# Kernel optimization log

Hardware: AMD Instinct MI355X
Metric: run time of the kernel (lower is better)

## Reference

```python
import jax, jax.numpy as jnp
from jax import lax
import numpy as np

D_MODEL = 4096
BATCH = 32
SEQ = 256
DEPTH = 2
DEC_BATCH = 8
DEC_SEQ = 1024
PAST_LEN = 512

GRID_W = 64
HEAD_DIM = 128
A_Q_HEADS = D_MODEL // (2 * HEAD_DIM)
A_KV_HEADS = A_Q_HEADS // 4
A_GROUPS = A_Q_HEADS // A_KV_HEADS
A_HALF_WIN = 128
A_BLOCK = 128
B_HEADS = D_MODEL // (2 * HEAD_DIM)
B_WIN_ROWS = 8
B_WIN_COLS = 16
A_WIDTH = A_Q_HEADS * HEAD_DIM
A_KV_WIDTH = A_KV_HEADS * HEAD_DIM
B_WIDTH = B_HEADS * HEAD_DIM
MIX_WIDTH = A_WIDTH + B_WIDTH
ATTN_SPLITS = (A_WIDTH, A_KV_WIDTH, A_KV_WIDTH, B_WIDTH, B_WIDTH, B_WIDTH, MIX_WIDTH)
ATTN_IN_WIDTH = sum(ATTN_SPLITS)
POOL_WINDOWS = (2, 4, 8, 16)
N_POOL_GROUPS = 4
POOL_WIDTH = D_MODEL
POOL_GROUP = POOL_WIDTH // N_POOL_GROUPS
ROPE_BASE = 10000.0
NORM_EPS = 1e-6
NEG_INF = -1e30
N_ATTN_LAYERS = (DEPTH + 1) // 2
N_POOL_LAYERS = DEPTH // 2


F32 = jnp.float32


def rmsnorm(x, g):
    xf = x.astype(F32)
    y = xf * lax.rsqrt(jnp.mean(xf * xf, axis=-1, keepdims=True) + NORM_EPS) * g.astype(F32)
    return y.astype(x.dtype)


def split_cols(a, widths):
    idx = [int(i) for i in np.cumsum(widths)[:-1]]
    return jnp.split(a, idx, axis=-1)


def axial_rope(n):
    t = jnp.arange(n)
    quarter = HEAD_DIM // 4
    inv_freq = ROPE_BASE ** (-jnp.arange(quarter, dtype=F32) / quarter)
    ang_r = (t // GRID_W).astype(F32)[:, None] * inv_freq
    ang_c = (t % GRID_W).astype(F32)[:, None] * inv_freq
    ang = jnp.concatenate([ang_r, ang_r, ang_c, ang_c], axis=-1)
    return jnp.cos(ang), jnp.sin(ang)


def apply_rope(x, cos, sin):
    quarter = HEAD_DIM // 4
    xr = x.reshape(x.shape[:-1] + (2, 2, quarter))
    rot = jnp.stack([-xr[..., 1, :], xr[..., 0, :]], axis=-2).reshape(x.shape)
    out = x.astype(F32) * cos[None, :, None, :] + rot.astype(F32) * sin[None, :, None, :]
    return out.astype(x.dtype)


def dense_attention(q, k, v, sink):
    b, n, hq, _ = q.shape
    kv = k.shape[2]
    g = hq // kv
    qg = q.reshape(b, n, kv, g, HEAD_DIM)
    s = jnp.einsum('bqkgd,bjkd->bkgqj', qg, k).astype(F32) * (HEAD_DIM ** -0.5)
    if sink is not None:
        s_sink = jnp.broadcast_to(sink.astype(F32).reshape(kv, g, 1, 1), s.shape[:-1] + (1,))
        s = jnp.concatenate([s, s_sink], axis=-1)
    p = jax.nn.softmax(s, axis=-1)[..., :n].astype(v.dtype)
    o = jnp.einsum('bkgqj,bjkd->bqkgd', p, v)
    return o.reshape(b, n, hq * HEAD_DIM)


def window_attention(q, k, v, ck, cv, sink):
    b, n = q.shape[:2]
    nb = n // A_BLOCK
    ctx_len = ck.shape[1]
    span = 3 * A_BLOCK
    scale = HEAD_DIM ** -0.5

    def band(t):
        tp = jnp.pad(t, ((0, 0), (A_BLOCK, A_BLOCK), (0, 0), (0, 0)))
        tp = tp.reshape(b, nb + 2, A_BLOCK, A_KV_HEADS, HEAD_DIM)
        return jnp.concatenate([tp[:, :nb], tp[:, 1:nb + 1], tp[:, 2:]], axis=2)

    kb, vb = band(k), band(v)
    qb = q.reshape(b, nb, A_BLOCK, A_KV_HEADS, A_GROUPS, HEAD_DIM)
    s_win = jnp.einsum('bnqkgd,bnjkd->bkgnqj', qb, kb).astype(F32) * scale
    qpos = jnp.arange(n).reshape(nb, A_BLOCK)
    kpos = jnp.arange(nb)[:, None] * A_BLOCK - A_BLOCK + jnp.arange(span)[None, :]
    valid = ((jnp.abs(qpos[:, :, None] - kpos[:, None, :]) <= A_HALF_WIN)
             & (kpos[:, None, :] >= 0) & (kpos[:, None, :] < n))
    s_win = jnp.where(valid, s_win, NEG_INF)
    s_ctx = jnp.einsum('bnqkgd,bjkd->bkgnqj', qb, ck).astype(F32) * scale
    s_sink = jnp.broadcast_to(sink.astype(F32).reshape(A_KV_HEADS, A_GROUPS, 1, 1, 1),
                              s_win.shape[:-1] + (1,))
    p = jax.nn.softmax(jnp.concatenate([s_win, s_ctx, s_sink], axis=-1), axis=-1)
    p_win = p[..., :span].astype(v.dtype)
    p_ctx = p[..., span:span + ctx_len].astype(v.dtype)
    o = (jnp.einsum('bkgnqj,bnjkd->bnqkgd', p_win, vb)
         + jnp.einsum('bkgnqj,bjkd->bnqkgd', p_ctx, cv))
    return o.reshape(b, n, A_Q_HEADS * HEAD_DIM)


def neighbourhood_attention(q, k, v, ck, cv, rpb):
    b, n = q.shape[:2]
    rows = n // GRID_W
    wr = min(B_WIN_ROWS, rows)
    kw = wr * GRID_W
    scale = HEAD_DIM ** -0.5
    r = jnp.arange(rows)
    row_start = jnp.clip(r - wr // 2, 0, rows - wr)
    row_idx = row_start[:, None] + jnp.arange(wr)[None, :]

    def gather_rows(t):
        tg = t.reshape(b, rows, GRID_W, B_HEADS, HEAD_DIM)[:, row_idx]
        return tg.reshape(b, rows, kw, B_HEADS, HEAD_DIM)

    kg, vg = gather_rows(k), gather_rows(v)
    qg = q.reshape(b, rows, GRID_W, B_HEADS, HEAD_DIM)
    s_nb = jnp.einsum('brchd,brjhd->bhrcj', qg, kg).astype(F32) * scale
    col = jnp.arange(GRID_W)
    col_start = jnp.clip(col - B_WIN_COLS // 2, 0, GRID_W - B_WIN_COLS)
    key_col = jnp.broadcast_to(col, (wr, GRID_W)).reshape(kw)
    key_row = jnp.repeat(row_idx, GRID_W, axis=1)
    col_ok = ((key_col[None, :] >= col_start[:, None])
              & (key_col[None, :] < col_start[:, None] + B_WIN_COLS))
    dr = jnp.clip(key_row - r[:, None] + B_WIN_ROWS - 1, 0, 2 * B_WIN_ROWS - 2)
    dc = jnp.clip(key_col[None, :] - col[:, None] + B_WIN_COLS - 1, 0, 2 * B_WIN_COLS - 2)
    bias = rpb[:, dr[:, None, :], dc[None, :, :]].astype(F32)
    s_nb = jnp.where(col_ok[None, None, None], s_nb + bias[None], NEG_INF)
    s_ctx = jnp.einsum('brchd,bjhd->bhrcj', qg, ck).astype(F32) * scale
    p = jax.nn.softmax(jnp.concatenate([s_nb, s_ctx], axis=-1), axis=-1)
    p_nb = p[..., :kw].astype(v.dtype)
    p_ctx = p[..., kw:].astype(v.dtype)
    o = (jnp.einsum('bhrcj,brjhd->brchd', p_nb, vg)
         + jnp.einsum('bhrcj,bjhd->brchd', p_ctx, cv))
    return o.reshape(b, n, B_HEADS * HEAD_DIM)


def attn_project(h, w_in):
    b, n = h.shape[:2]
    qa, ka, va, qb, kb, vb, gate = split_cols(h @ w_in, ATTN_SPLITS)
    heads = lambda t, nh: t.reshape(b, n, nh, HEAD_DIM)
    return (heads(qa, A_Q_HEADS), heads(ka, A_KV_HEADS), heads(va, A_KV_HEADS),
            heads(qb, B_HEADS), heads(kb, B_HEADS), heads(vb, B_HEADS), gate)


def attn_layer_context(h, w_in, sink, w_out):
    qa, ka, va, qb, kb, vb, gate = attn_project(h, w_in)
    oa = dense_attention(qa, ka, va, sink)
    ob = dense_attention(qb, kb, vb, None)
    o = jnp.concatenate([oa, ob], axis=-1) * jax.nn.silu(gate)
    return o @ w_out, ka, va, kb, vb


def attn_layer_latent(h, w_in, sink, rpb, w_out, ck_a, cv_a, ck_b, cv_b):
    qa, ka, va, qb, kb, vb, gate = attn_project(h, w_in)
    cos, sin = axial_rope(h.shape[1])
    qa = apply_rope(qa, cos, sin)
    ka = apply_rope(ka, cos, sin)
    oa = window_attention(qa, ka, va, ck_a, cv_a, sink)
    ob = neighbourhood_attention(qb, kb, vb, ck_b, cv_b, rpb)
    o = jnp.concatenate([oa, ob], axis=-1) * jax.nn.silu(gate)
    return o @ w_out


def pool_mixer(h, w_in, w_grp, scale, w_out):
    b, n = h.shape[:2]
    u, gate = jnp.split(h @ w_in, 2, axis=-1)
    ug = u.reshape(b, n, N_POOL_GROUPS, POOL_GROUP)
    cs = jnp.concatenate([jnp.zeros((b, 1, N_POOL_GROUPS, POOL_GROUP), F32),
                          jnp.cumsum(ug.astype(F32), axis=1)], axis=1)
    half = jnp.array(POOL_WINDOWS, dtype=jnp.int32) // 2
    t = jnp.arange(n)[:, None]
    lo = jnp.clip(t - half[None, :], 0, n)
    hi = jnp.clip(t + half[None, :], 0, n)
    gi = jnp.arange(N_POOL_GROUPS)[None, :]
    mean = (cs[:, hi, gi] - cs[:, lo, gi]) / (hi - lo).astype(F32)[None, :, :, None]
    pooled = mean.astype(u.dtype) - ug
    y = jnp.einsum('bngc,gcd->bngd', pooled, w_grp).reshape(b, n, POOL_WIDTH) * scale
    return (y * jax.nn.silu(gate)) @ w_out


def setup_inputs(seed: int = 0) -> dict:
    key = jax.random.key(seed)
    ks = jax.random.split(key, 20)
    nrm = lambda k, shape, s: jax.random.normal(k, shape, F32) * s
    d = D_MODEL
    return {
        'x_prompt': nrm(ks[0], (BATCH, SEQ, d), 1.0),
        'x_sample': nrm(ks[1], (DEC_BATCH, DEC_SEQ, d), 1.0),
        'c': nrm(ks[2], (DEC_BATCH, d), 1.0),
        'cache_a_k': nrm(ks[3], (DEC_BATCH, N_ATTN_LAYERS, PAST_LEN, A_KV_HEADS, HEAD_DIM), 1.0),
        'cache_a_v': nrm(ks[4], (DEC_BATCH, N_ATTN_LAYERS, PAST_LEN, A_KV_HEADS, HEAD_DIM), 1.0),
        'cache_b_k': nrm(ks[5], (DEC_BATCH, N_ATTN_LAYERS, PAST_LEN, B_HEADS, HEAD_DIM), 1.0),
        'cache_b_v': nrm(ks[6], (DEC_BATCH, N_ATTN_LAYERS, PAST_LEN, B_HEADS, HEAD_DIM), 1.0),
        'c_ctx': nrm(ks[7], (d,), 1.0),
        'w_ada': nrm(ks[8], (DEPTH, d, 3 * d), 0.5 * d ** -0.5),
        'b_ada': nrm(ks[9], (DEPTH, 3 * d), 0.02),
        'norm_g': 1.0 + nrm(ks[10], (DEPTH, d), 0.02),
        'w_in_attn': nrm(ks[11], (N_ATTN_LAYERS, d, ATTN_IN_WIDTH), d ** -0.5),
        'a_sink': nrm(ks[12], (N_ATTN_LAYERS, A_Q_HEADS), 0.5),
        'b_rpb': nrm(ks[13], (N_ATTN_LAYERS, B_HEADS, 2 * B_WIN_ROWS - 1, 2 * B_WIN_COLS - 1), 0.1),
        'w_out_attn': nrm(ks[14], (N_ATTN_LAYERS, MIX_WIDTH, d), MIX_WIDTH ** -0.5),
        'w_in_pool': nrm(ks[15], (N_POOL_LAYERS, d, 2 * POOL_WIDTH), d ** -0.5),
        'w_grp_pool': nrm(ks[16], (N_POOL_LAYERS, N_POOL_GROUPS, POOL_GROUP, POOL_GROUP), POOL_GROUP ** -0.5),
        'pool_scale': 1.0 + nrm(ks[17], (N_POOL_LAYERS, POOL_WIDTH), 0.02),
        'w_out_pool': nrm(ks[18], (N_POOL_LAYERS, POOL_WIDTH, d), POOL_WIDTH ** -0.5),
        'final_g': 1.0 + nrm(ks[19], (d,), 0.02),
    }

# ... rest of the reference not shown
```

## Files before the change

### kernel.hip

```cpp
#include <hip/hip_runtime.h>
#include <cstdio>
#include <cstdint>

#ifndef MK_N_LAUNCHES
#define MK_N_LAUNCHES 1
#endif

namespace pg8 {
#define PG8_LAS __attribute__((address_space(3)))
typedef unsigned short bf16_t;
typedef short bf16x8 __attribute__((ext_vector_type(8)));
typedef float f32x4 __attribute__((ext_vector_type(4)));
typedef unsigned u32x4 __attribute__((ext_vector_type(4)));
typedef int i32x4 __attribute__((ext_vector_type(4)));
typedef int i32x8 __attribute__((ext_vector_type(8)));
constexpr int BM = 256, BK = 64, HALF = 128, HTB = HALF * BK * 2  , STAGE_BYTES = 8 * HTB, NXCD = 8, WGM = 4;

__host__ __device__ __forceinline__ int lds_byte(int r, int c) { const int st = (r >> 4) * 2 + (c >> 5), rr = r & 15, cc = c & 31, ob = rr * 64 + cc * 2; return st * 1024 + (ob ^ (((ob >> 9) & 1) << 5)); }
__host__ __device__ __forceinline__ void stage_rc(int b, int& R, int& C) { const int st = b / 1024, sb = b % 1024, swz = sb ^ (((sb >> 9) & 1) << 5); R = (st >> 1) * 16 + swz / 64; C = (st & 1) * 32 + (swz % 64) / 2; }
__host__ __device__ __forceinline__ int perm32(int rho) { const int n = rho >> 4, i = rho & 15; return 8 * (i >> 2) + 4 * n + (i & 3); }

struct Unit { int pm, pn; };
struct Gemm { const bf16_t* A; const bf16_t* Bt; int M, N, K, lda, ldb, agrp, bgrp; };

struct StaticOrder {
    int nM, nN, nwg, G, c;
    __host__ __device__ void init(int M, int N, int G_, int c_) { nM = M / BM; nN = N / BM; nwg = nM * nN; G = G_; c = c_; }
    __host__ __device__ bool next(int i, Unit& u) const {
        const long L = (long)i * G + c; if (L >= nwg) return false;
        if (nM % 16 == 0 && nN % 2 == 0) {
            const int xcd = (int)(L % NXCD), off = (int)(L / NXCD), xr = xcd >> 1, xc = xcd & 1, nh = nN >> 1, sg = off / (4 * nh), r = off % (4 * nh);
            u.pm = (nM >> 2) * xr + 4 * sg + (r & 3); u.pn = xc * nh + (r >> 2); return true;
        }
        int wgid = (int)L; { const int q = nwg / NXCD, r = nwg % NXCD, xcd = wgid % NXCD, off = wgid / NXCD; wgid = (xcd < r ? xcd * (q + 1) : r * (q + 1) + (xcd - r) * q) + off; }
        const int nig = WGM * nN, gid = wgid / nig, fm = gid * WGM, gsz = (nM - fm) < WGM ? (nM - fm) : WGM;
        u.pm = fm + ((wgid % nig) % gsz); u.pn = (wgid % nig) / gsz; return true;
    }
    __device__ __forceinline__ void a_ready(const Unit&) const {}
    __device__ __forceinline__ void done(const Unit&) const {}
};

struct MixedOrder {
    StaticOrder L, C; int G, c;
    __host__ __device__ void init(int G_, int c_) { G = G_; c = c_; L.init(8192, 13312, 1, 0); C.init(8192, 8192, 1, 0); }
    __host__ __device__ bool next(int i, Unit& u) const {
        int idx;
        if (G == 256) { if (i < 9) idx = i * 256 + c; else if (c < 128 && i < 12) idx = 2304 + (i - 9) * 128 + c; else return false; }
        else idx = i * G + c;
        if (idx < L.nwg) { L.next(idx, u); u.pm += 32; return true; }
        const int j = idx - L.nwg; if (j >= C.nwg) return false;
        C.next(j, u); u.pn = u.pn < 8 ? u.pn : (u.pn < 16 ? u.pn + 4 : u.pn + 20); return true;
    }
    __device__ __forceinline__ void a_ready(const Unit&) const {}
    __device__ __forceinline__ void done(const Unit&) const {}
};
__device__ __forceinline__ unsigned cvt_pk_bf16(float lo, float hi) { unsigned r; asm volatile("v_cvt_pk_bf16_f32 %0, %1, %2" : "=v"(r) : "v"(lo), "v"(hi)); return r; }
__device__ __forceinline__ float bf_lo(unsigned w) { return __uint_as_float(w << 16); }
__device__ __forceinline__ float bf_hi(unsigned w) { return __uint_as_float(w & 0xffff0000u); }
__device__ __forceinline__ float silu_f(float x) { return x * __builtin_amdgcn_rcpf(1.0f + __builtin_amdgcn_exp2f(-1.4426950408889634f * x)); }

struct EpiBf16 {
    static constexpr bool PERM = true, AFTER_DRAIN = false;
    bf16_t* O; int ldc; size_t bst; float mul;
    __device__ __forceinline__ void operator()(const f32x4 (&acc)[2][2][4][2], const Unit& u, int wr, int wc, int fr, int fq) const {
        const int row0 = u.pm * BM + wr * 64 + fr, col0 = wc * 32 + 8 * fq;
        bf16_t* Ot = O + (size_t)(2 * u.pn) * bst + col0;
#pragma unroll
        for (int ai = 0; ai < 2; ++ai)
#pragma unroll
            for (int m = 0; m < 4; ++m) { bf16_t* rowp = Ot + (size_t)(row0 + ai * HALF + m * 16) * ldc;
#pragma unroll
                for (int bj = 0; bj < 2; ++bj) { const f32x4 v0 = acc[ai][bj][m][0] * mul, v1 = acc[ai][bj][m][1] * mul;
                    u32x4 w; w.x = cvt_pk_bf16(v0[0], v0[1]); w.y = cvt_pk_bf16(v0[2], v0[3]); w.z = cvt_pk_bf16(v1[0], v1[1]); w.w = cvt_pk_bf16(v1[2], v1[3]);
                    *(u32x4*)(rowp + bj * bst) = w; } }
    }
};
constexpr int ROPE_LD = 36;
struct EpiQKVG {
    static constexpr bool PERM = true, AFTER_DRAIN = false;
    bf16_t* O; int ldc; size_t bst; float mul; const PG8_LAS float* tab;
    __device__ __forceinline__ void operator()(const f32x4 (&acc)[2][2][4][2], const Unit& u, int wr, int wc, int fr, int fq) const {
        const int row0 = u.pm * BM + wr * 64 + fr;
        if (u.pn >= 10) {
            bf16_t* Ot = O + (size_t)(2 * u.pn) * bst + wc * 32 + 8 * fq;
#pragma unroll
            for (int ai = 0; ai < 2; ++ai)
#pragma unroll
                for (int m = 0; m < 4; ++m) { bf16_t* rowp = Ot + (size_t)(row0 + ai * HALF + m * 16) * ldc;
#pragma unroll
                    for (int bj = 0; bj < 2; ++bj) { const f32x4 v0 = acc[ai][bj][m][0] * mul, v1 = acc[ai][bj][m][1] * mul;
                        u32x4 w; w.x = cvt_pk_bf16(v0[0], v0[1]); w.y = cvt_pk_bf16(v0[2], v0[3]); w.z = cvt_pk_bf16(v1[0], v1[1]); w.w = cvt_pk_bf16(v1[2], v1[3]);
                        *(u32x4*)(rowp + bj * bst) = w; } }
            return;
        }
        const bool rot = u.pm >= 32; const int blk = wc & 1, i0 = 8 * fq;
        bf16_t* Ot = O + (size_t)(2 * u.pn + (wc >> 1)) * bst + blk * 64 + i0;
        f32x4 c0 = (f32x4){mul, mul, mul, mul}, c1 = c0, s0 = (f32x4){0.f, 0.f, 0.f, 0.f}, s1 = s0;
#define PG8_ROPE_LOAD(pos) do { const PG8_LAS float* tp = tab + (pos) * ROPE_LD + i0; c0 = *(const PG8_LAS f32x4*)tp * mul; c1 = *(const PG8_LAS f32x4*)(tp + 4) * mul; \
            s0 = *(const PG8_LAS f32x4*)(tp + 64 * ROPE_LD) * mul; s1 = *(const PG8_LAS f32x4*)(tp + 64 * ROPE_LD + 4) * mul; } while (0)
#define PG8_ROPE_ROW(ai, m) do { const int row = row0 + (ai) * HALF + (m) * 16; \
            const f32x4 l0 = acc[ai][0][m][0], l1 = acc[ai][0][m][1], h0 = acc[ai][1][m][0], h1 = acc[ai][1][m][1]; \
            const f32x4 a0 = l0 * c0 - h0 * s0, a1 = l1 * c1 - h1 * s1, b0 = h0 * c0 + l0 * s0, b1 = h1 * c1 + l1 * s1; \
            u32x4 wa, wb; wa.x = cvt_pk_bf16(a0[0], a0[1]); wa.y = cvt_pk_bf16(a0[2], a0[3]); wa.z = cvt_pk_bf16(a1[0], a1[1]); wa.w = cvt_pk_bf16(a1[2], a1[3]); \
            wb.x = cvt_pk_bf16(b0[0], b0[1]); wb.y = cvt_pk_bf16(b0[2], b0[3]); wb.z = cvt_pk_bf16(b1[0], b1[1]); wb.w = cvt_pk_bf16(b1[2], b1[3]); \
            bf16_t* rowp = Ot + (size_t)row * ldc; *(u32x4*)rowp = wa; *(u32x4*)(rowp + 32) = wb; } while (0)
        if (!rot || blk == 0) {
#pragma unroll
            for (int ai = 0; ai < 2; ++ai) {
                if (rot) PG8_ROPE_LOAD(((row0 + ai * HALF) & 1023) >> 6);
#pragma unroll
                for (int m = 0; m < 4; ++m) PG8_ROPE_ROW(ai, m);
            }
        } else {
#pragma unroll
            for (int m = 0; m < 4; ++m) {
                PG8_ROPE_LOAD((row0 + m * 16) & 63);
#pragma unroll
                for (int ai = 0; ai < 2; ++ai) PG8_ROPE_ROW(ai, m);
            }
        }
#undef PG8_ROPE_LOAD
#undef PG8_ROPE_ROW
    }
};
struct EpiKV {
    static constexpr bool PERM = true, AFTER_DRAIN = false;
    bf16_t* O; int ldc; size_t bst; float* nak; float* nav; float* nbk; float* nbv;
    __device__ __forceinline__ void operator()(const f32x4 (&acc)[2][2][4][2], const Unit& u, int wr, int wc, int fr, int fq) const {
        const int pn = u.pn, colt = pn < 4 ? 2048 + 256 * pn : 5120 + 256 * (pn - 4);
        const int row0 = u.pm * BM + wr * 64 + fr, col0 = wc * 32 + 8 * fq;
        bf16_t* Ot = O + (size_t)(colt >> 7) * bst + col0;
        float* fdst; int fld;
        if (pn < 2)       { fdst = nak + pn * 256;        fld = 512; }
        else if (pn < 4)  { fdst = nav + (pn - 2) * 256;  fld = 512; }
        else if (pn < 12) { fdst = nbk + (pn - 4) * 256;  fld = 2048; }
        else              { fdst = nbv + (pn - 12) * 256; fld = 2048; }
#pragma unroll
        for (int ai = 0; ai < 2; ++ai)
#pragma unroll
            for (int m = 0; m < 4; ++m) { const int row = row0 + ai * HALF + m * 16; bf16_t* rowp = Ot + (size_t)row * ldc;
#pragma unroll
                for (int bj = 0; bj < 2; ++bj) { const f32x4 v0 = acc[ai][bj][m][0], v1 = acc[ai][bj][m][1];
                    u32x4 w; w.x = cvt_pk_bf16(v0[0], v0[1]); w.y = cvt_pk_bf16(v0[2], v0[3]); w.z = cvt_pk_bf16(v1[0], v1[1]); w.w = cvt_pk_bf16(v1[2], v1[3]);
                    *(u32x4*)(rowp + bj * bst) = w;
                    float* fp = fdst + (size_t)row * fld + wc * 32 + 8 * fq + bj * HALF; *(f32x4*)fp = v0; *(f32x4*)(fp + 4) = v1; } }
    }
};
template <class TB, class TO, bool I8> struct EpiResT {
    static constexpr bool PERM = true, AFTER_DRAIN = false;
    const TB* baseP; const TB* baseS; TO* out; int ldc; const float* gate; float mul; const float* sa; const float* sb;
    __device__ __forceinline__ void operator()(const f32x4 (&acc)[2][2][4][2], const Unit& u, int wr, int wc, int fr, int fq) const {
        const int row0 = u.pm * BM + wr * 64 + fr, col0 = u.pn * BM + wc * 32 + 8 * fq;
        const int j = u.pm < 32 ? 0 : 1 + ((u.pm - 32) >> 2);
        const float* gv = gate + (size_t)j * 12288 + col0;
        const TB* bp = u.pm < 32 ? baseP + (size_t)row0 * ldc : baseS + (size_t)(row0 - 8192) * ldc;
        f32x4 g4[2][2];
#pragma unroll
        for (int bj = 0; bj < 2; ++bj)
#pragma unroll
            for (int n = 0; n < 2; ++n) { g4[bj][n] = *(const f32x4*)(gv + bj * HALF + 4 * n); if constexpr (I8) g4[bj][n] = g4[bj][n] * *(const f32x4*)(sb + col0 + bj * HALF + 4 * n); else g4[bj][n] = g4[bj][n] * mul; }
#pragma unroll
        for (int ai = 0; ai < 2; ++ai)
#pragma unroll
            for (int m = 0; m < 4; ++m) { const size_t ro = (size_t)(ai * HALF + m * 16) * ldc + col0; TO* op = out + (size_t)row0 * ldc + ro; const TB* ip = bp + ro;
                float sr = 1.0f; if constexpr (I8) sr = sa[row0 + ai * HALF + m * 16];
#pragma unroll
                for (int bj = 0; bj < 2; ++bj) { f32x4 b0, b1;
                    if constexpr (sizeof(TB) == 4) { b0 = *(const f32x4*)(ip + bj * HALF); b1 = *(const f32x4*)(ip + bj * HALF + 4); }
                    else { const u32x4 w = *(const u32x4*)(ip + bj * HALF); b0 = (f32x4){bf_lo(w.x), bf_hi(w.x), bf_lo(w.y), bf_hi(w.y)}; b1 = (f32x4){bf_lo(w.z), bf_hi(w.z), bf_lo(w.w), bf_hi(w.w)}; }
                    f32x4 a0, a1;
                    if constexpr (I8) { a0 = __builtin_convertvector(__builtin_bit_cast(i32x4, acc[ai][bj][m][0]), f32x4) * sr; a1 = __builtin_convertvector(__builtin_bit_cast(i32x4, acc[ai][bj][m][1]), f32x4) * sr; }
                    else { a0 = acc[ai][bj][m][0]; a1 = acc[ai][bj][m][1]; }
                    const f32x4 v0 = b0 + g4[bj][0] * a0, v1 = b1 + g4[bj][1] * a1;
                    if constexpr (sizeof(TO) == 4) { *(f32x4*)(op + bj * HALF) = v0; *(f32x4*)(op + bj * HALF + 4) = v1; }
                    else { u32x4 w; w.x = cvt_pk_bf16(v0[0], v0[1]); w.y = cvt_pk_bf16(v0[2], v0[3]); w.z = cvt_pk_bf16(v1[0], v1[1]); w.w = cvt_pk_bf16(v1[2], v1[3]); *(u32x4*)(op + bj * HALF) = w; } }
                asm volatile("" ::: "memory"); }
    }
};
struct EpiPool {
    static constexpr bool PERM = true, AFTER_DRAIN = false;
    bf16_t* O; int ldc; const bf16_t* G; int ldg; const float* scale;
    __device__ __forceinline__ void operator()(const f32x4 (&acc)[2][2][4][2], const Unit& u, int wr, int wc, int fr, int fq) const {
        const int row0 = u.pm * BM + wr * 64 + fr, col0 = u.pn * BM + wc * 32 + 8 * fq;
        f32x4 sc[2][2];
#pragma unroll
// ... 757 lines not shown
#pragma unroll
                for (int k = 0; k < 8; ++k) { const v4u w = raw[r][k]; v2u q;
                    q.x = pk4_i8(bflo(w[0]) * qi, bfhi(w[0]) * qi, bflo(w[1]) * qi, bfhi(w[1]) * qi); q.y = pk4_i8(bflo(w[2]) * qi, bfhi(w[2]) * qi, bflo(w[3]) * qi, bfhi(w[3]) * qi);
                    *(v2u*)(orow8 + k * 512) = q; }
                asm volatile("" ::: "memory");
            }
        }
    }
    __syncthreads();
}

__device__ __forceinline__ void norm0_phase(Frame& F) {
    LAS float* tA = (LAS float*)(F.lds + RING_OFF); LAS float* tB = tA + D;
    for (int rg = blockIdx.x; rg < M_TOK / 64; rg += F.G) {
        const int j = rg < NCTX / 64 ? 0 : 1 + (rg - NCTX / 64) / (LAT_L / 64);
        __syncthreads();
        for (int c = F.tid; c < D; c += NTHREADS) {
            float sh = F.b_ada[c], sc = F.b_ada[D + c];
            for (int s = 0; s < KSPLIT; ++s) { const float* p = F.modp + (((size_t)s * 2) * NCOND + j) * NMOD; sh += p[c]; sc += p[D + c]; }
            tA[c] = F.norm_g[c] * (1.0f + sc); tB[c] = sh;
        }
        __syncthreads();
#pragma unroll 1
        for (int hf = 0; hf < 4; ++hf) {
            const int row0 = rg * 64 + F.wave * 8 + hf * 2;
            f32x4 raw[2][16];
#pragma unroll
            for (int r = 0; r < 2; ++r) { const int row = row0 + r; const float* xr = (row < NCTX ? F.x_prompt + (size_t)row * D : F.x_sample + (size_t)(row - NCTX) * D) + F.lane * 4;
#pragma unroll
                for (int q = 0; q < 16; ++q) raw[r][q] = *(const f32x4*)(xr + q * 256); }
            asm volatile("" ::: "memory");
#pragma unroll
            for (int r = 0; r < 2; ++r) { const int row = row0 + r;
                float ss = 0.f;
#pragma unroll
                for (int q = 0; q < 16; ++q) { const f32x4 v = raw[r][q]; ss += (v.x * v.x + v.y * v.y) + (v.z * v.z + v.w * v.w); }
                const float rstd = rsqrtf(wave_sum(ss) * (1.0f / D) + NORM_EPS);
                bf16* orow = F.H16 + (size_t)row * LDA; unsigned char* orow8 = (unsigned char*)F.H + (size_t)row * LD8; const bool w16 = row < NCTX;
#pragma unroll
                for (int q = 0; q < 16; ++q) { const int c = q * 256 + F.lane * 4; const f32x4 a = *(const LAS f32x4*)(tA + c), b = *(const LAS f32x4*)(tB + c);
                    const f32x4 o = raw[r][q] * rstd * a + b;
                    if (w16) { v2u w; w.x = pk2(o.x, o.y); w.y = pk2(o.z, o.w); *(v2u*)(orow + c) = w; }
                    *(unsigned*)(orow8 + c) = pk4_fp8(o.x * S8_H, o.y * S8_H, o.z * S8_H, o.w * S8_H); }
                asm volatile("" ::: "memory");
            }
        }
    }
    __syncthreads();
}
__device__ __forceinline__ void p1_extras(Frame& F) {
    const int gt = blockIdx.x * NTHREADS + F.tid, NT = F.G * NTHREADS;
    for (int idx = gt; idx < 2 * NCOND * NMOD; idx += NT) {
        const int l = idx / (NCOND * NMOD), n = idx % NMOD; float v = F.b_ada[(size_t)l * NMOD + n];
        for (int s = 0; s < KSPLIT; ++s) v += F.modp[(size_t)s * 2 * NCOND * NMOD + idx];
        F.modf[idx] = v;
    }
}
__device__ __forceinline__ void cache_convert(Frame& F, int wt, int WT) {
    constexpr size_t NA8 = (size_t)LAT_B * PAST * 512 / 8, NB8 = (size_t)LAT_B * PAST * 2048 / 8, NTOT = 2 * NA8 + 2 * NB8;
    for (size_t i0 = wt; i0 < NTOT; i0 += (size_t)4 * WT) {
        f32x4 a[4], b[4]; bf16* dp[4];
#pragma unroll
        for (int u = 0; u < 4; ++u) { const size_t i = i0 + (size_t)u * WT; dp[u] = nullptr;
            if (i < NTOT) { const float* src; bf16* dst; size_t k = i;
                if (k < NA8) { src = F.cache_ak; dst = F.cak; } else if ((k -= NA8) < NA8) { src = F.cache_av; dst = F.cav; } else if ((k -= NA8) < NB8) { src = F.cache_bk; dst = F.cbk; } else { k -= NB8; src = F.cache_bv; dst = F.cbv; }
                a[u] = *(const f32x4*)(src + k * 8); b[u] = *(const f32x4*)(src + k * 8 + 4);
                const int lc = dst == F.cak || dst == F.cav ? 9 : 11;
                const size_t e = k * 8, row = e >> lc, col = e & (((size_t)1 << lc) - 1);
                dp[u] = dst + (col >> 7) * ((size_t)LAT_B * PAST * HD) + row * HD + (col & 127); } }
#pragma unroll
        for (int u = 0; u < 4; ++u) if (dp[u]) { v4u w; w.x = pk2(a[u].x, a[u].y); w.y = pk2(a[u].z, a[u].w); w.z = pk2(b[u].x, b[u].y); w.w = pk2(b[u].z, b[u].w); *(v4u*)dp[u] = w; }
    }
}


__device__ __forceinline__ void quant_weight_rows(Frame& F, const bf16* src, unsigned char* dst, float* sc, int nrows, int gw, int NGW) {
    for (int r0 = gw; r0 < nrows; r0 += 2 * NGW) {
        v4u x[2][8]; const int r1 = r0 + NGW < nrows ? r0 + NGW : r0;
#pragma unroll
        for (int q = 0; q < 8; ++q) { x[0][q] = *(const v4u*)(src + (size_t)r0 * LDA + q * 512 + F.lane * 8); x[1][q] = *(const v4u*)(src + (size_t)r1 * LDA + q * 512 + F.lane * 8); }
#pragma unroll
        for (int u = 0; u < 2; ++u) { const int r = u ? r1 : r0; if (u && r1 == r0) break;
            float mx = 1e-20f;
#pragma unroll
            for (int q = 0; q < 8; ++q)
#pragma unroll
                for (int e = 0; e < 4; ++e) mx = fmaxf(mx, fmaxf(fabsf(bflo(x[u][q][e])), fabsf(bfhi(x[u][q][e]))));
#pragma unroll
            for (int off = 1; off < 64; off <<= 1) mx = fmaxf(mx, __shfl_xor(mx, off));
            const float qi = 127.0f / mx; if (F.lane == 0) sc[r] = mx * (1.0f / 127.0f);
            unsigned char* o = dst + (size_t)r * LD8;
#pragma unroll
            for (int q = 0; q < 8; ++q) { v2u w; w.x = pk4_i8(bflo(x[u][q][0]) * qi, bfhi(x[u][q][0]) * qi, bflo(x[u][q][1]) * qi, bfhi(x[u][q][1]) * qi); w.y = pk4_i8(bflo(x[u][q][2]) * qi, bfhi(x[u][q][2]) * qi, bflo(x[u][q][3]) * qi, bfhi(x[u][q][3]) * qi);
                *(v2u*)(o + q * 512 + F.lane * 8) = w; } }
    }
}

__device__ __forceinline__ void side_jobs(Frame& F, int gw, int NGW) {
    quant_weight_rows(F, F.Wt_pin, F.Wq, F.sW, NPIN, gw, NGW); quant_weight_rows(F, F.Wt_pout, F.Wq2, F.sW2, D, gw, NGW);
    cache_convert(F, gw * 64 + F.lane, NGW * 64);
}
__device__ __forceinline__ att::Unit attn_make_unit(Frame& F, int w, int e) {
    const int kind = w >> 8, p = w & 255, idx = 2 * p + e;
    att::Unit u;
    u.kc = nullptr; u.vc = nullptr; u.nctx = 0; u.mask = 0; u.qpos0 = 0; u.kpos0 = 0; u.has_sink = 0; u.sink_i = 0; u.rpb = F.b_rpb;
    if (kind < 2) {
        const int b = idx >> 4, h = idx & 15; const size_t row0 = (size_t)b * CTX_L;
        const int qc = kind ? C_QB + h * HD : C_QA + h * HD, kcol = kind ? C_KB + h * HD : C_KA + (h >> 2) * HD, vcol = kind ? C_VB + h * HD : C_VA + (h >> 2) * HD, oc = kind * 2048 + h * HD;
        u.q = F.QKVG + qoff(row0, qc); u.kl = F.QKVG + qoff(row0, kcol); u.vl = F.QKVG + qoff(row0, vcol); u.nt = 4;
        if (kind == 0) { u.has_sink = 1; u.sink_i = h; }
        u.gate = F.QKVG + qoff(row0, C_GATE + oc); u.out = (unsigned char*)F.ATT + row0 * LD8 + oc;
    } else {
        const int qb = idx & 3, h = (idx >> 2) & 15, b = idx >> 6; const size_t seq0 = (size_t)NCTX + (size_t)b * LAT_L, row0 = seq0 + qb * 256;
        u.nctx = 8;
        if (kind == 2) {
            const int kstart = qb == 0 ? 0 : qb * 256 - 128, nloc = (qb == 0 || qb == 3) ? 6 : 8, kvh = h >> 2;
            u.q = F.QKVG + qoff(row0, C_QA + h * HD);
            u.kc = F.cak + ((size_t)kvh * LAT_B + b) * PAST * HD; u.vc = F.cav + ((size_t)kvh * LAT_B + b) * PAST * HD;
            u.kl = F.QKVG + qoff(seq0 + kstart, C_KA + kvh * HD); u.vl = F.QKVG + qoff(seq0 + kstart, C_VA + kvh * HD);
            u.nt = 8 + nloc; u.mask = 1; u.qpos0 = qb * 256; u.kpos0 = kstart; u.has_sink = 1; u.sink_i = h;
            u.gate = F.QKVG + qoff(row0, C_GATE + h * HD); u.out = (unsigned char*)F.ATT + row0 * LD8 + h * HD;
        } else {
            const int krow0 = qb < 2 ? 0 : (qb == 2 ? 4 : 8), nloc = (qb == 0 || qb == 3) ? 8 : 12;
            u.q = F.QKVG + qoff(row0, C_QB + h * HD);
            u.kc = F.cbk + ((size_t)h * LAT_B + b) * PAST * HD; u.vc = F.cbv + ((size_t)h * LAT_B + b) * PAST * HD;
            u.kl = F.QKVG + qoff(seq0 + krow0 * GRID_W, C_KB + h * HD); u.vl = F.QKVG + qoff(seq0 + krow0 * GRID_W, C_VB + h * HD);
            u.nt = 8 + nloc; u.mask = 2; u.qpos0 = qb * 4; u.kpos0 = krow0; u.rpb = F.b_rpb + (size_t)h * 15 * 31;
            u.gate = F.QKVG + qoff(row0, C_GATE + 2048 + h * HD); u.out = (unsigned char*)F.ATT + row0 * LD8 + 2048 + h * HD;
        }
    }
    return u;
}
__device__ __forceinline__ void attn_phase(Frame& F, char* lds, int wlimit = 1024) {
    const int nw = F.vcu < wlimit ? (wlimit - 1 - F.vcu) / F.G + 1 : 0, n = 2 * nw;
    if (n == 0) return;
    att::Regs R;
    if (F.tid < 16) ((float*)(lds + att::OFF_SINK))[F.tid] = F.a_sink[F.tid];
    const int rot = n == 8 ? 2 * ((F.vcu >> 3) & 3) : 0;
#define ATT_UNIT_OF(k_) attn_make_unit(F, F.vcu + ((n == 8 ? ((k_) + rot) & 7 : (k_)) >> 1) * F.G, (k_) & 1)
    att::Unit cur = ATT_UNIT_OF(0), nxt = cur;
    att::attn_prefetch(cur, R);
    for (int k = 0; k < n; ++k) {
        const bool has_next = k + 1 < n;
        if (has_next) nxt = ATT_UNIT_OF(k + 1);
        att::attn_unit(cur, has_next, nxt, R, lds, k > 0);
        cur = nxt;
    }
    att::attn_flush(R);
#undef ATT_UNIT_OF
}

__device__ __forceinline__ void pool_phase(Frame& F) {
    typedef float f32x2 __attribute__((ext_vector_type(2)));
    LAS float* pss = (LAS float*)(F.lds + RING_OFF);
    LAS float* qinv = pss + 16 * NTHREADS;
    const bf16* U = F.QKVG; unsigned char* Yq = (unsigned char*)F.ATT;
    const int col = F.tid * 8, half = 1 << (col >> 10);
    f32x2 psc2[4];
#pragma unroll
    for (int e = 0; e < 4; ++e) psc2[e] = (f32x2){F.pool_scale[col + 2 * e], F.pool_scale[col + 2 * e + 1]};
    for (int chunk = blockIdx.x; chunk < M_TOK / 64; chunk += F.G) {
        const int m0 = chunk * 64; int seq0, n;
        if (m0 < NCTX) { seq0 = m0 & ~(CTX_L - 1); n = CTX_L; } else { seq0 = NCTX + ((m0 - NCTX) & ~(LAT_L - 1)); n = LAT_L; }
        const int tl0 = m0 - seq0; const bf16* up = U + (size_t)seq0 * NPIN + col;
        f32x2 S2[4];
#pragma unroll
        for (int e = 0; e < 4; ++e) S2[e] = (f32x2){0.f, 0.f};
        { const int lo = tl0 - half < 0 ? 0 : tl0 - half, hi = tl0 + half > n ? n : tl0 + half;
          for (int tt = lo; tt < hi; ++tt) { const v4u ww = *(const v4u*)(up + (size_t)tt * NPIN);
#pragma unroll
              for (int e = 0; e < 4; ++e) S2[e] = S2[e] + (f32x2){bflo(ww[e]), bfhi(ww[e])}; } }
#pragma unroll 1
        for (int sub = 0; sub < 4; ++sub) {
            v4u yb[16];
#pragma unroll
            for (int grp = 0; grp < 4; ++grp) {
                const int tg = tl0 + sub * 16 + grp * 4;
                v4u cur[4], gat[4], add[4], rem[4];
#pragma unroll
                for (int j = 0; j < 4; ++j) { const int t = tg + j; const int ta = t + half < n ? t + half : t, tr = t - half >= 0 ? t - half : t;
                    cur[j] = *(const v4u*)(up + (size_t)t * NPIN); gat[j] = *(const v4u*)(up + (size_t)t * NPIN + D);
                    add[j] = *(const v4u*)(up + (size_t)ta * NPIN); rem[j] = *(const v4u*)(up + (size_t)tr * NPIN); }
                asm volatile("" ::: "memory");
#pragma unroll
                for (int j = 0; j < 4; ++j) { const int t = tg + j;
                    const int lo = t - half < 0 ? 0 : t - half, hi = t + half > n ? n : t + half; const float inv = __builtin_amdgcn_rcpf((float)(hi - lo));
                    const bool ha = t + half < n, hr = t - half >= 0;
                    float ss = 0.f;
#pragma unroll
                    for (int e = 0; e < 4; ++e) {
                        const f32x2 u2 = {bflo(cur[j][e]), bfhi(cur[j][e])}, g2 = {bflo(gat[j][e]), bfhi(gat[j][e])};
                        const f32x2 m2 = (S2[e] * inv - u2) * psc2[e];
                        const f32x2 t2 = g2 * -1.4426950408889634f; f32x2 d2 = {__builtin_amdgcn_exp2f(t2.x), __builtin_amdgcn_exp2f(t2.y)}; d2 = d2 + 1.0f;
                        const f32x2 r2 = {__builtin_amdgcn_rcpf(d2.x), __builtin_amdgcn_rcpf(d2.y)}, y2 = m2 * (g2 * r2);
                        ss = fmaxf(ss, fmaxf(fabsf(y2.x), fabsf(y2.y)));
                        yb[grp * 4 + j][e] = pk2(y2.x, y2.y);
                        const unsigned aw = ha ? add[j][e] : 0u, rw = hr ? rem[j][e] : 0u;
                        S2[e] = S2[e] + ((f32x2){bflo(aw), bfhi(aw)} - (f32x2){bflo(rw), bfhi(rw)}); }
                    pss[(grp * 4 + j) * NTHREADS + F.tid] = ss; }
                asm volatile("" ::: "memory");
            }
            __syncthreads();
            { const int tok = F.tid >> 5, part = F.tid & 31; float a = 0.f;
#pragma unroll
              for (int i = 0; i < 16; ++i) a = fmaxf(a, pss[tok * NTHREADS + part * 16 + i]);
#pragma unroll
              for (int off = 1; off < 32; off <<= 1) a = fmaxf(a, __shfl_xor(a, off));
              if (part == 0) { const float step = fmaxf(a, 1e-20f) * (1.0f / 127.0f); qinv[tok] = 1.0f / step; F.sA1[seq0 + tl0 + sub * 16 + tok] = step; } }
            __syncthreads();
#pragma unroll
            for (int j = 0; j < 16; ++j) { const float qi = qinv[j]; float q[8];
#pragma unroll
                for (int e = 0; e < 4; ++e) { q[2 * e] = bflo(yb[j][e]) * qi; q[2 * e + 1] = bfhi(yb[j][e]) * qi; }
                v2u w; w.x = pk4_i8(q[0], q[1], q[2], q[3]); w.y = pk4_i8(q[4], q[5], q[6], q[7]);
                *(v2u*)(Yq + (size_t)(seq0 + tl0 + sub * 16 + j) * LD8 + col) = w; }
        }
    }
    __syncthreads();
}

__device__ __forceinline__ void final_norm_phase(Frame& F) {
    const int gw = F.vcu * NWAVES + F.wave, NGW = F.G * NWAVES;
    v2u raw[16];
    if (gw < M_TOK) { const bf16* xr = F.X2 + (size_t)gw * D;
#pragma unroll
        for (int q = 0; q < 16; ++q) raw[q] = *(const v2u*)(xr + q * 256 + F.lane * 4); }
    for (int row = gw; row < M_TOK; row += NGW) {
        float* yr = F.out + OFF_Y + (size_t)row * D;
        f32x4 v[16]; float ss = 0.f;
#pragma unroll
        for (int q = 0; q < 16; ++q) { const v2u w = raw[q]; v[q] = (f32x4){bflo(w.x), bfhi(w.x), bflo(w.y), bfhi(w.y)}; ss += (v[q].x * v[q].x + v[q].y * v[q].y) + (v[q].z * v[q].z + v[q].w * v[q].w); }
        if (row + NGW < M_TOK) { const bf16* xn = F.X2 + (size_t)(row + NGW) * D;
#pragma unroll
            for (int q = 0; q < 16; ++q) raw[q] = *(const v2u*)(xn + q * 256 + F.lane * 4); }
        const float rstd = rsqrtf(wave_sum(ss) * (1.0f / D) + NORM_EPS);
#pragma unroll
        for (int q = 0; q < 16; ++q) { const int c = q * 256 + F.lane * 4; const f32x4 g = *(const f32x4*)(F.final_g + c); *(f32x4*)(yr + c) = v[q] * rstd * g; }
    }
}

constexpr int N_PHASES = 12;
constexpr int N_LAUNCHES = MK_N_LAUNCHES;
struct Args { const float* in[20]; float* out; unsigned char* ws; int ph_lo, ph_hi; };
static_assert(sizeof(Args) == 20 * 8 + 8 + 8 + 8, "Args has no padding");
__global__ void __launch_bounds__(NTHREADS, 2) fwd_kernel(Args args) {
    extern __shared__ __attribute__((aligned(16))) unsigned char lds[];
    Frame F;
    F.lds = (LAS unsigned char*)lds;
    F.MISC = (volatile LAS unsigned*)(F.lds + MISC_OFF);
    F.tid = threadIdx.x; F.lane = F.tid & 63; F.wave = __builtin_amdgcn_readfirstlane(F.tid >> 6);
    F.G = gridDim.x; { const int bx = blockIdx.x; F.vcu = (F.G % 8 == 0) ? (bx % 8) * (F.G / 8) + bx / 8 : bx; }
    unsigned char* ws = args.ws;
    F.ctl = (gu32*)(ws + WS_CTL);
    F.x_prompt = args.in[0]; F.x_sample = args.in[1]; F.c_lat = args.in[2]; F.cache_ak = args.in[3]; F.cache_av = args.in[4]; F.cache_bk = args.in[5]; F.cache_bv = args.in[6];
    F.c_ctx = args.in[7]; F.w_ada = args.in[8]; F.b_ada = args.in[9]; F.norm_g = args.in[10]; F.w_in_attn = args.in[11]; F.a_sink = args.in[12]; F.b_rpb = args.in[13];
    F.w_out_attn = args.in[14]; F.w_in_pool = args.in[15]; F.w_grp = args.in[16]; F.pool_scale = args.in[17]; F.w_out_pool = args.in[18]; F.final_g = args.in[19];
    F.out = args.out;
    F.modp = (float*)(ws + WS_MODP); F.modf = (float*)(ws + WS_MODF); F.X1 = (bf16*)(ws + WS_X1); F.X2 = (bf16*)(ws + WS_X2); F.sA1 = (float*)(ws + WS_SCL); F.sW = F.sA1 + M_TOK; F.sW2 = F.sW + NPIN; F.Wq = ws + WS_WQ; F.Wq2 = ws + WS_WQ2;
    F.Wt_in = (bf16*)(ws + WS_WIN); F.Wt_kv = (bf16*)(ws + WS_WKV); F.H16 = (bf16*)(ws + WS_H16); F.Wt_out = (bf16*)(ws + WS_WOUT); F.Wt_pin = (bf16*)(ws + WS_WPIN); F.Wt_grp = (bf16*)(ws + WS_WGRP); F.Wt_pout = (bf16*)(ws + WS_WPOUT); F.Wu = (bf16*)(ws + WS_WU);
    F.cak = (bf16*)(ws + WS_CAK); F.cav = (bf16*)(ws + WS_CAV); F.cbk = (bf16*)(ws + WS_CBK); F.cbv = (bf16*)(ws + WS_CBV);
    F.rope_tab = (float*)(ws + WS_ROPE);
    F.H = (bf16*)(ws + WS_H); F.QKVG = (bf16*)(ws + WS_QKVG); F.ATT = (bf16*)(ws + WS_ATT);
    for (int u = F.tid; u < (LDS_BYTES - LDSCTL_OFF) / 4; u += NTHREADS) ((LAS unsigned*)(F.lds + LDSCTL_OFF))[u] = 0u;
    __syncthreads();
    XcdBarrier bar; bar.bar = (unsigned*)(F.ctl + CW_BAR); bar.x = 0; bar.st = nullptr;
    if (N_LAUNCHES == 1) bar = xcd_barrier_post((unsigned*)(F.ctl + CW_BAR), F.MISC + 8);
#define GRID_BAR() do { if (N_LAUNCHES == 1) xcd_barrier(bar); } while (0)
    const int lo = args.ph_lo, hi = args.ph_hi;
#define REFRESH() do { int t_ = threadIdx.x; asm volatile("" : "+v"(t_)); F.tid = t_; F.lane = t_ & 63; F.wave = __builtin_amdgcn_readfirstlane(t_ >> 6); } while (0)
#ifndef PROBE_REP
#define PROBE_REP -1
#endif
#ifndef PROBE_ATT_LIMIT
#define PROBE_ATT_LIMIT 1024
#endif
#define IN(k) (lo <= (k) && (k) < hi)
#define REPS(k) for (int rep_ = 0; rep_ < ((k) == PROBE_REP ? 2 : 1); ++rep_)
#define BOTH(k) (IN(k) && IN((k) + 1))
    typedef pg8::bf16_t pb;

    if (IN(0)) REPS(0) { REFRESH(); if (rep_) GRID_BAR(); p0_prologue(F); if (BOTH(0)) GRID_BAR(); }
    if (IN(1)) REPS(1) { REFRESH(); if (rep_) GRID_BAR(); p1_extras(F); norm0_phase(F);
        {
            pg8::Gemm g{(const pb*)F.Wt_grp, (const pb*)F.Wu, D, D, 1024, LDG, LDA, 0, 4}; pg8::StaticOrder S; S.init(D, D, F.G, (int)blockIdx.x);
            pg8::EpiBf16 E{(pb*)F.Wt_pin, LDA, 128, 1.0f};
            pg8::gemm_phase<pg8::EpiBf16, pg8::StaticOrder, true, true>(F.lds + RING_OFF, g, S, E);
        }
        if (BOTH(1)) GRID_BAR(); }
    if (IN(2)) REPS(2) { REFRESH(); if (rep_) GRID_BAR();
        for (int e = F.tid; e < 4096; e += NTHREADS) ((LAS float*)(F.lds + ROPE_LDS_OFF))[(e >> 5) * pg8::ROPE_LD + (e & 31)] = F.rope_tab[e];
        __syncthreads();
        {
            pg8::Gemm g{(const pb*)F.H16, (const pb*)F.Wt_kv, NCTX, 5120, D, LDA, LDA, 0, 0}; pg8::StaticOrder S; S.init(NCTX, 5120, F.G, F.G - 1 - (int)blockIdx.x);
            pg8::EpiKV E{(pb*)F.QKVG, HD, QBLK_STRIDE, F.out + OFF_NAK, F.out + OFF_NAV, F.out + OFF_NBK, F.out + OFF_NBV};
            pg8::gemm_phase<pg8::EpiKV, pg8::StaticOrder, true, true>(F.lds + RING_OFF, g, S, E);
        }
        {
            pg8::Gemm g{(const pb*)F.H, (const pb*)F.Wt_in, M_TOK, NIN, D, LD8, LD8, 0, 0}; pg8::MixedOrder S; S.init(F.G, (int)blockIdx.x);
            pg8::EpiQKVG E{(pb*)F.QKVG, HD, QBLK_STRIDE, 1.0f / (S8_H * S8_W), (const PG8_LAS float*)(F.lds + ROPE_LDS_OFF)};
            pg8::gemm_phase<pg8::EpiQKVG, pg8::MixedOrder, true, true, 1>(F.lds + RING_OFF, g, S, E);
        }
#ifndef PROBE_SIDE
#define PROBE_SIDE 1
#endif
        if (F.G == 256 && blockIdx.x >= 128) { REFRESH(); for (int sj_ = 0; sj_ < PROBE_SIDE; ++sj_) side_jobs(F, ((int)blockIdx.x - 128) * NWAVES + F.wave, 128 * NWAVES); }
        if (BOTH(2)) GRID_BAR();
    }
    if (IN(3) && F.G != 256) { REFRESH(); side_jobs(F, F.vcu * NWAVES + F.wave, F.G * NWAVES); if (BOTH(3)) GRID_BAR(); }
    if (IN(4)) REPS(4) { REFRESH(); if (rep_) GRID_BAR(); attn_phase(F, (char*)lds + RING_OFF, rep_ ? PROBE_ATT_LIMIT : 1024); if (BOTH(4)) GRID_BAR(); }
    if (IN(5)) REPS(5) { REFRESH(); if (rep_) GRID_BAR();
        pg8::Gemm g{(const pb*)F.ATT, (const pb*)F.Wt_out, M_TOK, D, D, LD8, LD8, 0, 0}; pg8::StaticOrder S; S.init(M_TOK, D, F.G, (int)blockIdx.x);
        typedef pg8::EpiResT<float, pb, false> Epi2;
        Epi2 E{F.x_prompt, F.x_sample, (pb*)F.X1, D, F.modf + 2 * D, 1.0f / (S8_W * S8_ATT), nullptr, nullptr};
        pg8::gemm_phase<Epi2, pg8::StaticOrder, true, true, 1>(F.lds + RING_OFF, g, S, E);
        if (BOTH(5)) GRID_BAR();
    }
    if (IN(6)) REPS(6) { REFRESH(); if (rep_) GRID_BAR(); norm1_phase(F); if (BOTH(6)) GRID_BAR(); }
    if (IN(7)) REPS(7) { REFRESH(); if (rep_) GRID_BAR();
        pg8::Gemm g{(const pb*)F.H, (const pb*)F.Wq, M_TOK, NPIN, D, LD8, LD8, 0, 0}; pg8::StaticOrder S; S.init(M_TOK, NPIN, F.G, (int)blockIdx.x);
        pg8::EpiI8 E{(pb*)F.QKVG, NPIN, F.sA1, F.sW};
        pg8::gemm_phase<pg8::EpiI8, pg8::StaticOrder, true, true, 2>(F.lds + RING_OFF, g, S, E);
        if (BOTH(7)) GRID_BAR();
    }
    if (IN(8)) REPS(8) { REFRESH(); if (rep_) GRID_BAR(); pool_phase(F); if (BOTH(8)) GRID_BAR(); }
    if (IN(10)) REPS(10) { REFRESH(); if (rep_) GRID_BAR();
        pg8::Gemm g{(const pb*)F.ATT, (const pb*)F.Wq2, M_TOK, D, D, LD8, LD8, 0, 0}; pg8::StaticOrder S; S.init(M_TOK, D, F.G, (int)blockIdx.x);
        typedef pg8::EpiResT<pb, pb, true> Epi5;
        Epi5 E{(const pb*)F.X1, (const pb*)F.X1 + (size_t)NCTX * D, (pb*)F.X2, D, F.modf + (size_t)NCOND * NMOD + 2 * D, 1.0f, F.sA1, F.sW2};
        pg8::gemm_phase<Epi5, pg8::StaticOrder, true, true, 2>(F.lds + RING_OFF, g, S, E);
        if (BOTH(10)) GRID_BAR();
    }
    if (IN(11)) REPS(11) { REFRESH(); if (rep_) GRID_BAR(); final_norm_phase(F); }
#undef IN
#undef REPS
#undef REFRESH
#undef BOTH
#undef GRID_BAR
}

extern "C" void kernel_launch(void* const* d_in, const int* in_sizes, int n_in, void* d_out, int out_size, void* d_ws, size_t ws_size, hipStream_t stream) {
    static int grid = 0;
    if (grid == 0) {
        if (n_in != 20 || (size_t)out_size != OUT_TOTAL || ws_size < WS_END) { fprintf(stderr, "kernel_launch: unexpected shapes: n_in %d out %d ws %zu (need %zu)\n", n_in, out_size, ws_size, (size_t)WS_END); grid = -1; return; }
        int dev = 0, cus = 0, per_cu = 0;
        if (hipGetDevice(&dev) != hipSuccess || hipDeviceGetAttribute(&cus, hipDeviceAttributeMultiprocessorCount, dev) != hipSuccess) { grid = -1; return; }
        if (hipFuncSetAttribute((const void*)fwd_kernel, hipFuncAttributeMaxDynamicSharedMemorySize, LDS_BYTES) != hipSuccess) { fprintf(stderr, "kernel_launch: hipFuncSetAttribute failed\n"); grid = -1; return; }
        if (hipOccupancyMaxActiveBlocksPerMultiprocessor(&per_cu, (const void*)fwd_kernel, NTHREADS, LDS_BYTES) != hipSuccess || per_cu < 1) fprintf(stderr, "kernel_launch: occupancy query says %d\n", per_cu);
        (void)hipGetLastError();
        grid = cus;
    }
    if (grid < 0) return;
    if (hipMemsetAsync((char*)d_ws + WS_CTL, 0, CTL_ZERO_BYTES, stream) != hipSuccess) return;
    Args a{};
    for (int i = 0; i < 20; ++i) a.in[i] = (const float*)d_in[i];
    a.out = (float*)d_out; a.ws = (unsigned char*)d_ws;
    if (N_LAUNCHES == 1) { a.ph_lo = 0; a.ph_hi = N_PHASES; hipLaunchKernelGGL(fwd_kernel, dim3(grid), dim3(NTHREADS), LDS_BYTES, stream, a); }
    else for (int p = 0; p < N_PHASES; ++p) { a.ph_lo = p; a.ph_hi = p + 1; hipLaunchKernelGGL(fwd_kernel, dim3(grid), dim3(NTHREADS), LDS_BYTES, stream, a); }
    const hipError_t le = hipPeekAtLastError();
    if (le != hipSuccess) fprintf(stderr, "kernel_launch: launch failed: %s\n", hipGetErrorName(le));
}
```

Baseline: 2.716 ms.

## Cache pooling window rows in an LDS ring and software-pipeline gate loads

The pooling phase now keeps the last 16 token rows of u per thread in an LDS ring buffer, so the current and removed rows are read from LDS instead of being reloaded from global memory. Gate and add rows for the next group of four tokens are double-buffered in registers to overlap loads with compute. The quantisation sub-block shrinks from 16 to 8 tokens, with a per-wave max reduction. Separately, the static GEMM tile order gets a specialised XCD-aware mapping for nM=64 with nN of 16 or 32. The trade-offs are more LDS use, an extra __syncthreads pair per 8 tokens, and the risk that the new tile order changes L2 locality.

```diff
diff --git a/kernel.hip b/kernel.hip
--- a/kernel.hip
+++ b/kernel.hip
@@ -28,9 +28,9 @@
     __host__ __device__ void init(int M, int N, int G_, int c_) { nM = M / BM; nN = N / BM; nwg = nM * nN; G = G_; c = c_; }
     __host__ __device__ bool next(int i, Unit& u) const {
         const long L = (long)i * G + c; if (L >= nwg) return false;
-        if (nM % 16 == 0 && nN % 2 == 0) {
-            const int xcd = (int)(L % NXCD), off = (int)(L / NXCD), xr = xcd >> 1, xc = xcd & 1, nh = nN >> 1, sg = off / (4 * nh), r = off % (4 * nh);
-            u.pm = (nM >> 2) * xr + 4 * sg + (r & 3); u.pn = xc * nh + (r >> 2); return true;
+        if (nM == 64 && (nN == 16 || nN == 32) && G % NXCD == 0) {
+            const int xcd = (int)(L % NXCD), off = (int)(L / NXCD), xr = xcd >> 1, xc = xcd & 1, sg = off / (2 * nN), r = off % (2 * nN), ch = r >> 5, s = r & 31;
+            u.pm = 16 * xr + 4 * sg + (s & 3); u.pn = xc * (nN >> 1) + ch * 8 + (s >> 2); return true;
         }
         int wgid = (int)L; { const int q = nwg / NXCD, r = nwg % NXCD, xcd = wgid % NXCD, off = wgid / NXCD; wgid = (xcd < r ? xcd * (q + 1) : r * (q + 1) + (xcd - r) * q) + off; }
         const int nig = WGM * nN, gid = wgid / nig, fm = gid * WGM, gsz = (nM - fm) < WGM ? (nM - fm) : WGM;
@@ -1094,8 +1094,10 @@
 
 __device__ __forceinline__ void pool_phase(Frame& F) {
     typedef float f32x2 __attribute__((ext_vector_type(2)));
-    LAS float* pss = (LAS float*)(F.lds + RING_OFF);
-    LAS float* qinv = pss + 16 * NTHREADS;
+    LAS v4u* ring = (LAS v4u*)(F.lds + RING_OFF) + F.tid;
+    LAS float* pss = (LAS float*)(F.lds + RING_OFF + 16 * NTHREADS * 16);
+    LAS float* qinv = pss + 8 * NTHREADS;
+    static_assert(16 * NTHREADS * 16 + 8 * NTHREADS * 4 + 64 <= RING_BYTES, "pool LDS");
     const bf16* U = F.QKVG; unsigned char* Yq = (unsigned char*)F.ATT;
     const int col = F.tid * 8, half = 1 << (col >> 10);
     f32x2 psc2[4];
@@ -1109,54 +1111,57 @@
 #pragma unroll
         for (int e = 0; e < 4; ++e) S2[e] = (f32x2){0.f, 0.f};
         { const int lo = tl0 - half < 0 ? 0 : tl0 - half, hi = tl0 + half > n ? n : tl0 + half;
-          for (int tt = lo; tt < hi; ++tt) { const v4u ww = *(const v4u*)(up + (size_t)tt * NPIN);
+          for (int tt = lo; tt < hi; ++tt) { const v4u ww = *(const v4u*)(up + (size_t)tt * NPIN); ring[(tt & 15) * NTHREADS] = ww;
 #pragma unroll
               for (int e = 0; e < 4; ++e) S2[e] = S2[e] + (f32x2){bflo(ww[e]), bfhi(ww[e])}; } }
+        v4u gat[2][4], add[2][4];
+#define POOL_LOAD(b, g) do { _Pragma("unroll") for (int j = 0; j < 4; ++j) { const int t = tl0 + (g) * 4 + j; const int ta = t + half < n ? t + half : t; \
+            gat[b][j] = *(const v4u*)(up + (size_t)t * NPIN + D); add[b][j] = *(const v4u*)(up + (size_t)ta * NPIN); } } while (0)
+        POOL_LOAD(0, 0);
 #pragma unroll 1
-        for (int sub = 0; sub < 4; ++sub) {
-            v4u yb[16];
-#pragma unroll
-            for (int grp = 0; grp < 4; ++grp) {
-                const int tg = tl0 + sub * 16 + grp * 4;
-                v4u cur[4], gat[4], add[4], rem[4];
-#pragma unroll
-                for (int j = 0; j < 4; ++j) { const int t = tg + j; const int ta = t + half < n ? t + half : t, tr = t - half >= 0 ? t - half : t;
-                    cur[j] = *(const v4u*)(up + (size_t)t * NPIN); gat[j] = *(const v4u*)(up + (size_t)t * NPIN + D);
-                    add[j] = *(const v4u*)(up + (size_t)ta * NPIN); rem[j] = *(const v4u*)(up + (size_t)tr * NPIN); }
+        for (int sub = 0; sub < 8; ++sub) {
+            v4u yb[8];
+#pragma unroll
+            for (int gi = 0; gi < 2; ++gi) {
+                const int g = sub * 2 + gi, gn = g + 1 < 16 ? g + 1 : 15;
+                POOL_LOAD(gi ^ 1, gn);
                 asm volatile("" ::: "memory");
 #pragma unroll
-                for (int j = 0; j < 4; ++j) { const int t = tg + j;
+                for (int j = 0; j < 4; ++j) { const int t = tl0 + g * 4 + j;
                     const int lo = t - half < 0 ? 0 : t - half, hi = t + half > n ? n : t + half; const float inv = __builtin_amdgcn_rcpf((float)(hi - lo));
                     const bool ha = t + half < n, hr = t - half >= 0;
+                    const v4u cur = ring[(t & 15) * NTHREADS], rem = ring[((t - half) & 15) * NTHREADS];
+                    if (ha) ring[((t + half) & 15) * NTHREADS] = add[gi][j];
                     float ss = 0.f;
 #pragma unroll
                     for (int e = 0; e < 4; ++e) {
-                        const f32x2 u2 = {bflo(cur[j][e]), bfhi(cur[j][e])}, g2 = {bflo(gat[j][e]), bfhi(gat[j][e])};
+                        const f32x2 u2 = {bflo(cur[e]), bfhi(cur[e])}, g2 = {bflo(gat[gi][j][e]), bfhi(gat[gi][j][e])};
                         const f32x2 m2 = (S2[e] * inv - u2) * psc2[e];
                         const f32x2 t2 = g2 * -1.4426950408889634f; f32x2 d2 = {__builtin_amdgcn_exp2f(t2.x), __builtin_amdgcn_exp2f(t2.y)}; d2 = d2 + 1.0f;
                         const f32x2 r2 = {__builtin_amdgcn_rcpf(d2.x), __builtin_amdgcn_rcpf(d2.y)}, y2 = m2 * (g2 * r2);
                         ss = fmaxf(ss, fmaxf(fabsf(y2.x), fabsf(y2.y)));
-                        yb[grp * 4 + j][e] = pk2(y2.x, y2.y);
-                        const unsigned aw = ha ? add[j][e] : 0u, rw = hr ? rem[j][e] : 0u;
+                        yb[gi * 4 + j][e] = pk2(y2.x, y2.y);
+                        const unsigned aw = ha ? add[gi][j][e] : 0u, rw = hr ? rem[e] : 0u;
                         S2[e] = S2[e] + ((f32x2){bflo(aw), bfhi(aw)} - (f32x2){bflo(rw), bfhi(rw)}); }
-                    pss[(grp * 4 + j) * NTHREADS + F.tid] = ss; }
+                    pss[(gi * 4 + j) * NTHREADS + F.tid] = ss; }
                 asm volatile("" ::: "memory");
             }
             __syncthreads();
-            { const int tok = F.tid >> 5, part = F.tid & 31; float a = 0.f;
-#pragma unroll
-              for (int i = 0; i < 16; ++i) a = fmaxf(a, pss[tok * NTHREADS + part * 16 + i]);
-#pragma unroll
-              for (int off = 1; off < 32; off <<= 1) a = fmaxf(a, __shfl_xor(a, off));
-              if (part == 0) { const float step = fmaxf(a, 1e-20f) * (1.0f / 127.0f); qinv[tok] = 1.0f / step; F.sA1[seq0 + tl0 + sub * 16 + tok] = step; } }
+            { const int tok = F.wave; float a = 0.f;
+#pragma unroll
+              for (int i = 0; i < 8; ++i) a = fmaxf(a, pss[tok * NTHREADS + i * 64 + F.lane]);
+#pragma unroll
+              for (int off = 1; off < 64; off <<= 1) a = fmaxf(a, __shfl_xor(a, off));
+              if (F.lane == 0) { const float step = fmaxf(a, 1e-20f) * (1.0f / 127.0f); qinv[tok] = 1.0f / step; F.sA1[seq0 + tl0 + sub * 8 + tok] = step; } }
             __syncthreads();
 #pragma unroll
-            for (int j = 0; j < 16; ++j) { const float qi = qinv[j]; float q[8];
+            for (int j = 0; j < 8; ++j) { const float qi = qinv[j]; float q[8];
 #pragma unroll
                 for (int e = 0; e < 4; ++e) { q[2 * e] = bflo(yb[j][e]) * qi; q[2 * e + 1] = bfhi(yb[j][e]) * qi; }
                 v2u w; w.x = pk4_i8(q[0], q[1], q[2], q[3]); w.y = pk4_i8(q[4], q[5], q[6], q[7]);
-                *(v2u*)(Yq + (size_t)(seq0 + tl0 + sub * 16 + j) * LD8 + col) = w; }
-        }
+                *(v2u*)(Yq + (size_t)(seq0 + tl0 + sub * 8 + j) * LD8 + col) = w; }
+        }
+#undef POOL_LOAD
     }
     __syncthreads();
 }
```

Measured after the change: 2.706 ms, median of 3. About the same (-0.3%).
